# Performance work log

Hardware: AMD Instinct MI355X
Metric: run time of the kernel (lower is better)

## Reference

```python
import jax, jax.numpy as jnp
from jax import lax

D_MODEL = 2048
BATCH = 1
SEQ = 8192
DEPTH = 2

GRID_W = 64
CTX_LEN = 256
HEAD_DIM = 128
N_HEADS = D_MODEL // HEAD_DIM
NA_HEADS = N_HEADS // 2
NA_WIN_H = 8
NA_WIN_W = 16
SW_HEADS = N_HEADS - NA_HEADS
SW_KV_HEADS = 2
SW_RADIUS = 128
GQA_HEADS = N_HEADS
GQA_KV_HEADS = 4
BLOCK = 128
D_FF = ((8 * D_MODEL // 3 + 255) // 256) * 256
MACARON_WEIGHT = 0.5
ROPE_THETA = 10000.0
EPS = 1e-6
NEG_INF = -1e30
N_MOD = 9
N_EVEN = (DEPTH + 1) // 2
N_ODD = DEPTH // 2
AB_IN = (NA_HEADS + SW_HEADS + 2 * NA_HEADS + 2 * SW_KV_HEADS) * HEAD_DIM
C_IN = (GQA_HEADS + 2 * GQA_KV_HEADS) * HEAD_DIM
ATTN_SCALE = HEAD_DIM ** -0.5


def rms_norm(x, g):
    xf = x.astype(jnp.float32)
    y = xf * lax.rsqrt(jnp.mean(xf * xf, axis=-1, keepdims=True) + EPS)
    return (y * g.astype(jnp.float32)).astype(x.dtype)


def modulate(x, g, shift, scale):
    return rms_norm(x, g) * (1 + scale) + shift


def heads(t, n):
    return t.reshape(t.shape[:-1] + (n, HEAD_DIM))


def swiglu(h, w_gate, w_up, w_down):
    return (jax.nn.silu(h @ w_gate) * (h @ w_up)) @ w_down


def axial_rope_tables(n_tokens):
    t = jnp.arange(n_tokens)
    row = (t // GRID_W).astype(jnp.float32)
    col = (t % GRID_W).astype(jnp.float32)
    axis_dim = HEAD_DIM // 2
    inv = ROPE_THETA ** (-jnp.arange(0, axis_dim, 2, dtype=jnp.float32) / axis_dim)
    ang = jnp.concatenate([row[:, None] * inv, col[:, None] * inv], axis=-1)
    return jnp.cos(ang), jnp.sin(ang)


def apply_rope(x, cos, sin):
    x1, x2 = jnp.split(x.astype(jnp.float32), 2, axis=-1)
    c = cos[None, :, None, :]
    s = sin[None, :, None, :]
    return jnp.concatenate([x1 * c - x2 * s, x1 * s + x2 * c], axis=-1).astype(x.dtype)


def ctx_self_attention(q, k, v, sink=None):
    B, L, Hq, d = q.shape
    Hk = k.shape[2]
    G = Hq // Hk
    qg = q.reshape(B, L, Hk, G, d)
    s = jnp.einsum('blkgd,bmkd->bkglm', qg, k).astype(jnp.float32) * ATTN_SCALE
    if sink is not None:
        sk = jnp.broadcast_to(sink.reshape(Hk, G)[None, :, :, None, None].astype(jnp.float32), s.shape[:-1] + (1,))
        s = jnp.concatenate([s, sk], axis=-1)
    p = jax.nn.softmax(s, axis=-1)[..., :L].astype(v.dtype)
    o = jnp.einsum('bkglm,bmkd->blkgd', p, v)
    return o.reshape(B, L, Hq * d)


def neighbourhood_attention(q, k, v, kc, vc, rel_bias):
    B, S, H, d = q.shape
    rows = S // GRID_W
    wh = min(NA_WIN_H, rows)
    ww = NA_WIN_W
    n_win = wh * ww
    col = jnp.arange(GRID_W)
    cs = jnp.clip(col - ww // 2, 0, GRID_W - ww)
    col_idx = cs[:, None] + jnp.arange(ww)[None, :]
    dc = col_idx - col[:, None]

    def row_block(r):
        rs = jnp.clip(r - wh // 2, 0, rows - wh)
        row_idx = rs + jnp.arange(wh)
        dr = row_idx - r
        tok = (row_idx[None, :, None] * GRID_W + col_idx[:, None, :]).reshape(GRID_W, n_win)
        kw = jnp.take(k, tok, axis=1)
        vw = jnp.take(v, tok, axis=1)
        qr = lax.dynamic_slice_in_dim(q, r * GRID_W, GRID_W, axis=1)
        bias = rel_bias[:, dr[None, :, None] + NA_WIN_H - 1, dc[:, None, :] + NA_WIN_W - 1]
        bias = bias.reshape(H, GRID_W, n_win).astype(jnp.float32)
        s_win = jnp.einsum('bqhd,bqnhd->bhqn', qr, kw).astype(jnp.float32) * ATTN_SCALE + bias[None]
        s_ctx = jnp.einsum('bqhd,bmhd->bhqm', qr, kc).astype(jnp.float32) * ATTN_SCALE
        p = jax.nn.softmax(jnp.concatenate([s_win, s_ctx], axis=-1), axis=-1).astype(v.dtype)
        return (jnp.einsum('bhqn,bqnhd->bqhd', p[..., :n_win], vw)
                + jnp.einsum('bhqm,bmhd->bqhd', p[..., n_win:], vc))

    out = lax.map(row_block, jnp.arange(rows))
    return out.transpose(1, 0, 2, 3, 4).reshape(B, S, H * d)


def sliding_window_attention(q, k, v, kc, vc, sink):
    B, S, Hq, d = q.shape
    Hk = k.shape[2]
    G = Hq // Hk
    L = kc.shape[1]
    nb = S // BLOCK
    pad = ((0, 0), (BLOCK, BLOCK), (0, 0), (0, 0))

    def bands(t):
        tp = jnp.pad(t, pad).reshape(B, nb + 2, BLOCK, Hk, d)
        return jnp.concatenate([tp[:, :-2], tp[:, 1:-1], tp[:, 2:]], axis=2)

    kb = bands(k)
    vb = bands(v)
    qb = q.reshape(B, nb, BLOCK, Hk, G, d)
    s_win = jnp.einsum('bnikgd,bnjkd->bnkgij', qb, kb).astype(jnp.float32) * ATTN_SCALE
    i = jnp.arange(BLOCK)[:, None]
    j = jnp.arange(3 * BLOCK)[None, :]
    rel = j - BLOCK - i
    kpos = jnp.arange(nb)[:, None] * BLOCK - BLOCK + jnp.arange(3 * BLOCK)[None, :]
    valid = (jnp.abs(rel) <= SW_RADIUS)[None] & ((kpos >= 0) & (kpos < S))[:, None, :]
    s_win = jnp.where(valid[None, :, None, None], s_win, NEG_INF)
    s_ctx = jnp.einsum('bnikgd,bmkd->bnkgim', qb, kc).astype(jnp.float32) * ATTN_SCALE
    s_sink = jnp.broadcast_to(sink.reshape(Hk, G)[None, None, :, :, None, None].astype(jnp.float32),
                              s_win.shape[:-1] + (1,))
    p = jax.nn.softmax(jnp.concatenate([s_win, s_ctx, s_sink], axis=-1), axis=-1).astype(v.dtype)
    nw = 3 * BLOCK
    o = (jnp.einsum('bnkgij,bnjkd->bnikgd', p[..., :nw], vb)
         + jnp.einsum('bnkgim,bmkd->bnikgd', p[..., nw:nw + L], vc))
    return o.reshape(B, S, Hq * d)


def dense_block_attention(q, k, v, kc, vc):
    B, S, Hq, d = q.shape
    Hk = k.shape[2]
    G = Hq // Hk
    nb = S // BLOCK
    kk = jnp.concatenate([k, kc], axis=1)
    vv = jnp.concatenate([v, vc], axis=1)
    qb = q.reshape(B, nb, BLOCK, Hk, G, d).transpose(1, 0, 2, 3, 4, 5)

    def blk(qi):
        s = jnp.einsum('bikgd,bjkd->bkgij', qi, kk).astype(jnp.float32) * ATTN_SCALE
        p = jax.nn.softmax(s, axis=-1).astype(vv.dtype)
        return jnp.einsum('bkgij,bjkd->bikgd', p, vv)

    o = lax.map(blk, qb)
    return o.transpose(1, 0, 2, 3, 4, 5).reshape(B, S, Hq * d)


def mixer_na_sw(h, hc, w_in, w_out, na_qg, na_kg, rel_bias, sw_qg, sw_kg, sink, cos, sin, with_ctx):
    qa_d = NA_HEADS * HEAD_DIM
    q_d = qa_d + SW_HEADS * HEAD_DIM
    kva = NA_HEADS * HEAD_DIM
    kvb = SW_KV_HEADS * HEAD_DIM

    def q_split(p):
        qa = rms_norm(heads(p[..., :qa_d], NA_HEADS), na_qg)
        qb = rms_norm(heads(p[..., qa_d:], SW_HEADS), sw_qg)
        return qa, qb

    def kv_split(p):
        ka = rms_norm(heads(p[..., :kva], NA_HEADS), na_kg)
        va = heads(p[..., kva:2 * kva], NA_HEADS)
        kb = rms_norm(heads(p[..., 2 * kva:2 * kva + kvb], SW_KV_HEADS), sw_kg)
        vb = heads(p[..., 2 * kva + kvb:], SW_KV_HEADS)
        return ka, va, kb, vb

    p = h @ w_in
    qa, qb = q_split(p[..., :q_d])
    ka, va, kb, vb = kv_split(p[..., q_d:])
    qb = apply_rope(qb, cos, sin)
    kb = apply_rope(kb, cos, sin)
    ka_c, va_c, kb_c, vb_c = kv_split(hc @ w_in[:, q_d:])
    o_a = neighbourhood_attention(qa, ka, va, ka_c, va_c, rel_bias)
    o_b = sliding_window_attention(qb, kb, vb, kb_c, vb_c, sink)
    out = jnp.concatenate([o_a, o_b], axis=-1) @ w_out
    out_c = None
    if with_ctx:
        qa_c, qb_c = q_split(hc @ w_in[:, :q_d])
        out_c = jnp.concatenate([ctx_self_attention(qa_c, ka_c, va_c),
                                 ctx_self_attention(qb_c, kb_c, vb_c, sink)], axis=-1) @ w_out
    return out, out_c


def mixer_gqa(h, hc, w_in, w_out, q_gain, k_gain, cos, sin, with_ctx):
    qd = GQA_HEADS * HEAD_DIM
    kd = GQA_KV_HEADS * HEAD_DIM
    p = h @ w_in
    q = apply_rope(rms_norm(heads(p[..., :qd], GQA_HEADS), q_gain), cos, sin)
    k = apply_rope(rms_norm(heads(p[..., qd:qd + kd], GQA_KV_HEADS), k_gain), cos, sin)
    v = heads(p[..., qd + kd:], GQA_KV_HEADS)
    pc = hc @ w_in[:, qd:]
    kc = rms_norm(heads(pc[..., :kd], GQA_KV_HEADS), k_gain)
    vc = heads(pc[..., kd:], GQA_KV_HEADS)
    out = dense_block_attention(q, k, v, kc, vc) @ w_out
    out_c = None
    if with_ctx:
        qc = rms_norm(heads(hc @ w_in[:, :qd], GQA_HEADS), q_gain)
        out_c = ctx_self_attention(qc, kc, vc) @ w_out
    return out, out_c


def setup_inputs(seed: int = 0) -> dict:
    key = jax.random.key(seed)
    ks = jax.random.split(key, 24)
    f32 = jnp.float32
    nrm = lambda k, shape, s: jax.random.normal(k, shape, f32) * s
    gain = lambda k, shape: 1.0 + 0.02 * jax.random.normal(k, shape, f32)
    return {
        'x': nrm(ks[0], (BATCH, SEQ, D_MODEL), 1.0),
        'c': nrm(ks[1], (BATCH, D_MODEL), 1.0),
        'ctx': nrm(ks[2], (BATCH, CTX_LEN, D_MODEL), 1.0),
        'c_ctx': nrm(ks[3], (D_MODEL,), 1.0),
        'adaln_w': nrm(ks[4], (DEPTH, D_MODEL, N_MOD * D_MODEL), 0.5 * D_MODEL ** -0.5),
        'adaln_b': nrm(ks[5], (DEPTH, N_MOD * D_MODEL), 0.02),
        'norm_g': gain(ks[6], (DEPTH, 3, D_MODEL)),
        'ffn_w_gate': nrm(ks[7], (DEPTH, 2, D_MODEL, D_FF), D_MODEL ** -0.5),
        'ffn_w_up': nrm(ks[8], (DEPTH, 2, D_MODEL, D_FF), D_MODEL ** -0.5),
        'ffn_w_down': nrm(ks[9], (DEPTH, 2, D_FF, D_MODEL), D_FF ** -0.5),
        'ab_w_in': nrm(ks[10], (N_EVEN, D_MODEL, AB_IN), D_MODEL ** -0.5),
        'ab_w_out': nrm(ks[11], (N_EVEN, N_HEADS * HEAD_DIM, D_MODEL), (N_HEADS * HEAD_DIM) ** -0.5),
        'na_q_gain': gain(ks[12], (N_EVEN, HEAD_DIM)),
        'na_k_gain': gain(ks[13], (N_EVEN, HEAD_DIM)),
        'na_rel_bias': nrm(ks[14], (N_EVEN, NA_HEADS, 2 * NA_WIN_H - 1, 2 * NA_WIN_W - 1), 0.1),
        'sw_q_gain': gain(ks[15], (N_EVEN, HEAD_DIM)),
        'sw_k_gain': gain(ks[16], (N_EVEN, HEAD_DIM)),
        'sw_sink': nrm(ks[17], (N_EVEN, SW_HEADS), 0.5),
        'gqa_w_in': nrm(ks[18], (N_ODD, D_MODEL, C_IN), D_MODEL ** -0.5),
        'gqa_w_out': nrm(ks[19], (N_ODD, GQA_HEADS * HEAD_DIM, D_MODEL), (GQA_HEADS * HEAD_DIM) ** -0.5),
        'gqa_q_gain': gain(ks[20], (N_ODD, HEAD_DIM)),
        'gqa_k_gain': gain(ks[21], (N_ODD, HEAD_DIM)),
    }


def reference(x, c, ctx, c_ctx, adaln_w, adaln_b, norm_g, ffn_w_gate, ffn_w_up, ffn_w_down,
              ab_w_in, ab_w_out, na_q_gain, na_k_gain, na_rel_bias, sw_q_gain, sw_k_gain, sw_sink,
              gqa_w_in, gqa_w_out, gqa_q_gain, gqa_k_gain):
    S = x.shape[1]
    cos, sin = axial_rope_tables(S)
    xc = ctx
    for i in range(DEPTH):
        with_ctx = i < DEPTH - 1
        m = [t[:, None, :] for t in jnp.split(jax.nn.silu(c) @ adaln_w[i] + adaln_b[i], N_MOD, axis=-1)]
        mc = jnp.split(jax.nn.silu(c_ctx) @ adaln_w[i] + adaln_b[i], N_MOD, axis=-1)
        wa = (ffn_w_gate[i, 0], ffn_w_up[i, 0], ffn_w_down[i, 0])
        x = x + MACARON_WEIGHT * m[2] * swiglu(modulate(x, norm_g[i, 0], m[0], m[1]), *wa)
        xc = xc + MACARON_WEIGHT * mc[2] * swiglu(modulate(xc, norm_g[i, 0], mc[0], mc[1]), *wa)
# ... rest of the reference not shown
```

## Files before the change

kernel.hip:

```cpp
#include <hip/hip_runtime.h>
#include <hip/hip_cooperative_groups.h>
#include <cstdio>
#include <cstdint>
namespace cg = cooperative_groups;

#ifndef REPMASK
#define REPMASK 0
#endif
#ifndef MK_MULTI
#define MK_MULTI 0
#endif

constexpr int SEQ = 8192, CTXL = 256, MT = SEQ + CTXL, DM = 2048, FF = 5632, NMODV = 9 * DM;
constexpr int AB_IN = 4608, C_IN = 3072, GRIDW = 64;
constexpr float EPS = 1e-6f;
constexpr int NPHASE = 21;
constexpr int NSPLIT_DOWN = 22, NT_SPLIT_DOWN = 4;
constexpr int NSPLIT_OUT = 16, NT_SPLIT_OUT = 2;

constexpr size_t MiB = 1u << 20;
constexpr size_t WS_MOD = 0;
constexpr size_t WS_BAR = 512 * 1024, BAR_BYTES = 16384;
constexpr size_t WS_XC = 1 * MiB;
constexpr size_t WS_PART = 4 * MiB;
// ... 14 lines not shown
constexpr int XCH_OFF = 131072;
constexpr int MISC_OFF = 141312;

typedef unsigned short bf16_t;
typedef short bf16x8 __attribute__((ext_vector_type(8)));
typedef short s16x4 __attribute__((ext_vector_type(4)));
typedef float f32x4 __attribute__((ext_vector_type(4)));
typedef float f32x2 __attribute__((ext_vector_type(2)));
typedef float f32x16 __attribute__((ext_vector_type(16)));
typedef unsigned u32x4 __attribute__((ext_vector_type(4)));
typedef unsigned u32x2 __attribute__((ext_vector_type(2)));
#define LAS __attribute__((address_space(3)))

__device__ __forceinline__ unsigned cvt_pk_bf16(float lo, float hi) { unsigned r; asm volatile("v_cvt_pk_bf16_f32 %0, %1, %2" : "=v"(r) : "v"(lo), "v"(hi)); return r; }
__device__ __forceinline__ int TID() { int t = threadIdx.x; asm volatile("" : "+v"(t)); return t; }
__device__ __forceinline__ int BID() { int b = blockIdx.x; asm volatile("" : "+s"(b)); return b; }
__device__ __forceinline__ float bf2f(unsigned short b) { return __uint_as_float(((unsigned)b) << 16); }
__device__ __forceinline__ float wave_sum(float v) {
#pragma unroll
    for (int o = 1; o < 64; o <<= 1) v += __shfl_xor(v, o);
    return v;
}

namespace pg8 {
constexpr int BM = 256, BK = 64, HALF = 128, HTB = HALF * BK * 2, STAGE_BYTES = 8 * HTB, NXCD = 8, WGM = 8;
__host__ __device__ __forceinline__ int lds_byte(int r, int c) { const int st = (r >> 4) * 2 + (c >> 5), rr = r & 15, cc = c & 31, ob = rr * 64 + cc * 2; return st * 1024 + (ob ^ (((ob >> 9) & 1) << 5)); }
__host__ __device__ __forceinline__ void stage_rc(int b, int& R, int& C) { const int st = b / 1024, sb = b % 1024, swz = sb ^ (((sb >> 9) & 1) << 5); R = (st >> 1) * 16 + swz / 64; C = (st & 1) * 32 + (swz % 64) / 2; }
__host__ __device__ __forceinline__ int perm32(int rho) { const int n = rho >> 4, i = rho & 15; return 8 * (i >> 2) + 4 * n + (i & 3); }

__host__ __device__ __forceinline__ int permrope(int s) { return 64 * ((s >> 4) & 1) + 16 * (s >> 5) + (s & 15); }
struct Unit { int pm, pn, k0, nt, split; };
struct Gemm { const bf16_t* A; const bf16_t* Bt; int K; };

struct Sched {
    int nM, nN, nwg, G, c, nt_full, nsplit_units, split_nt, split_pm;
    __device__ __forceinline__ void init(int nM_, int nN_, int K, int G_, int c_, int nsplit, int snt, int spm) {
        nM = nM_; nN = nN_; nwg = nM * nN; G = G_; c = c_; nt_full = K / BK; nsplit_units = nsplit * nN_; split_nt = snt; split_pm = spm; }
    __device__ __forceinline__ bool next(int i, Unit& u) const {
        const long L = (long)i * G + c;
        const bool reg = L < nwg; const int s = reg ? 0 : (int)(L - nwg);
        if (!reg && s >= nsplit_units) return false;
        int wgid = reg ? (int)L : 0; { const int q = nwg / NXCD, r = nwg % NXCD, xcd = wgid % NXCD, off = wgid / NXCD; wgid = (xcd < r ? xcd * (q + 1) : r * (q + 1) + (xcd - r) * q) + off; }
        const int nig = WGM * nN, gid = wgid / nig, fm = gid * WGM, gsz = (nM - fm) < WGM ? (nM - fm) : WGM;
        const int pm_r = fm + ((wgid % nig) % gsz), pn_r = (wgid % nig) / gsz;
        const int pn_s = s % nN, sp_s = s / nN;
        u.pm = __builtin_amdgcn_readfirstlane(reg ? pm_r : split_pm); u.pn = __builtin_amdgcn_readfirstlane(reg ? pn_r : pn_s);
        u.split = __builtin_amdgcn_readfirstlane(reg ? -1 : sp_s); u.k0 = __builtin_amdgcn_readfirstlane(reg ? 0 : sp_s * split_nt); u.nt = __builtin_amdgcn_readfirstlane(reg ? nt_full : split_nt);
        return true;
    }
};

__device__ __forceinline__ float silu_mul(float g, float u) { const float e = __builtin_amdgcn_exp2f(-g * 1.4426950408889634f); return g * __builtin_amdgcn_rcpf(1.0f + e) * u; }
struct EpiSwiGLU {
    static constexpr int PERM = 1;
    bf16_t* O; int ldc;
    __device__ __forceinline__ void operator()(const f32x4 (&acc)[2][2][4][2], const Unit& u, int wr, int wc, int fr, int fq) const {
        asm volatile("" : "+v"(fr), "+v"(fq));
        const int row0 = u.pm * BM + wr * 64 + fr; const int col0 = u.pn * HALF + wc * 32 + 8 * fq;
#pragma unroll
        for (int ai = 0; ai < 2; ++ai)
#pragma unroll
            for (int m = 0; m < 4; ++m) { bf16_t* rowp = O + (size_t)(row0 + ai * HALF + m * 16) * ldc + col0;
                const f32x4 g0 = acc[ai][0][m][0], g1 = acc[ai][0][m][1], u0 = acc[ai][1][m][0], u1 = acc[ai][1][m][1];
                u32x4 w; w.x = cvt_pk_bf16(silu_mul(g0[0], u0[0]), silu_mul(g0[1], u0[1])); w.y = cvt_pk_bf16(silu_mul(g0[2], u0[2]), silu_mul(g0[3], u0[3]));
                w.z = cvt_pk_bf16(silu_mul(g1[0], u1[0]), silu_mul(g1[1], u1[1])); w.w = cvt_pk_bf16(silu_mul(g1[2], u1[2]), silu_mul(g1[3], u1[3]));
                *(u32x4*)rowp = w; }
    }
};
struct EpiResid {
    static constexpr int PERM = 0;
    const float* Xs; float* X; const float* gate; float coef; float* part;
    __device__ __forceinline__ void operator()(const f32x4 (&acc)[2][2][4][2], const Unit& u, int wr, int wc, int fr, int fq) const {
        asm volatile("" : "+v"(fr), "+v"(fq));
        const int col0 = u.pn * BM + wc * 32 + 4 * fq;
        if (u.split < 0) {
            f32x4 gv[2][2];
#pragma unroll
            for (int bj = 0; bj < 2; ++bj)
#pragma unroll
                for (int n = 0; n < 2; ++n) gv[bj][n] = *(const f32x4*)(gate + col0 + bj * HALF + n * 16) * coef;
#pragma unroll
            for (int ai = 0; ai < 2; ++ai)
#pragma unroll
                for (int m = 0; m < 4; ++m) { const size_t roff = (size_t)(u.pm * BM + ai * HALF + wr * 64 + m * 16 + fr) * DM + col0; float* rowp = X + roff; const float* rows = Xs + roff;
#pragma unroll
                    for (int bj = 0; bj < 2; ++bj)
#pragma unroll
                        for (int n = 0; n < 2; ++n) { *(f32x4*)(rowp + bj * HALF + n * 16) = *(const f32x4*)(rows + bj * HALF + n * 16) + gv[bj][n] * acc[ai][bj][m][n]; }
                    asm volatile("" ::: "memory"); }
        } else {
            float* base = part + (size_t)u.split * 256 * DM;
#pragma unroll
            for (int ai = 0; ai < 2; ++ai)
#pragma unroll
                for (int m = 0; m < 4; ++m) { float* rowp = base + (size_t)(ai * HALF + wr * 64 + m * 16 + fr) * DM + col0;
#pragma unroll
                    for (int bj = 0; bj < 2; ++bj)
#pragma unroll
                        for (int n = 0; n < 2; ++n) *(f32x4*)(rowp + bj * HALF + n * 16) = acc[ai][bj][m][n]; }
        }
    }
};

struct EpiQK {
    static constexpr int PERM = 2;
    bf16_t* O; int ldc; int layer; const float* g0; const float* g1; const float* g2; const float* g3; LAS float* xch;
    __device__ __forceinline__ void operator()(const f32x4 (&acc)[2][2][4][2], const Unit& u, int wr, int wc, int fr, int fq) const {
        asm volatile("" : "+v"(fr), "+v"(fq));
        const int pn = u.pn;
        const float* const q0 = g0; const float* const q1 = g1; const float* const q2 = g2; const float* const q3 = g3; const int lay = layer;
        const int kind0 = (pn < 4) ? 1 : ((pn < 8) ? 2 : ((pn < 12) ? 1 : ((pn == 16) ? 2 : 0))), kind1 = (pn < 10) ? 2 : 0;
        const float* const gain0 = (pn < 4) ? q0 : ((pn < 8) ? q1 : ((pn < 12) ? q2 : q3)); const float* const gain1 = (pn < 8) ? q0 : q1;
        const int kind = lay == 0 ? kind0 : kind1; const float* const gain = lay == 0 ? gain0 : gain1;
        const bool latent = u.pm < SEQ / 256;
        const int dl = 16 * wc + 4 * fq;
        bf16_t* obase = O + (size_t)(u.pm * BM + wr * 64 + fr) * ldc + pn * BM + dl;
        if (kind == 0) {
#pragma unroll
            for (int ai = 0; ai < 2; ++ai)
#pragma unroll
                for (int m = 0; m < 4; ++m)
#pragma unroll
                    for (int bj = 0; bj < 2; ++bj) { bf16_t* p = obase + (size_t)(ai * HALF + m * 16) * ldc + bj * HALF; const f32x4 x1 = acc[ai][bj][m][0], x2 = acc[ai][bj][m][1];
                        u32x2 w1, w2; w1.x = cvt_pk_bf16(x1[0], x1[1]); w1.y = cvt_pk_bf16(x1[2], x1[3]); w2.x = cvt_pk_bf16(x2[0], x2[1]); w2.y = cvt_pk_bf16(x2[2], x2[3]);
                        *(u32x2*)p = w1; *(u32x2*)(p + 64) = w2; }
            return;
        }
        LAS float* xr = xch + ((wr * 128 + fr) * 8 + wc);
#pragma unroll
        for (int ai = 0; ai < 2; ++ai)
#pragma unroll
            for (int m = 0; m < 4; ++m)
#pragma unroll
                for (int bj = 0; bj < 2; ++bj) { const f32x4 x1 = acc[ai][bj][m][0], x2 = acc[ai][bj][m][1];
                    float s = (x1[0] * x1[0] + x1[1] * x1[1]) + (x1[2] * x1[2] + x1[3] * x1[3]) + (x2[0] * x2[0] + x2[1] * x2[1]) + (x2[2] * x2[2] + x2[3] * x2[3]);
                    s += __shfl_xor(s, 16); s += __shfl_xor(s, 32);
                    if (fq == 0) xr[(ai * 64 + m * 16) * 8 + bj * 4] = s; }
        asm volatile("s_waitcnt lgkmcnt(0)" ::: "memory"); __builtin_amdgcn_s_barrier(); asm volatile("" ::: "memory");
        const f32x4 ga = *(const f32x4*)(gain + dl), gb = *(const f32x4*)(gain + 64 + dl);
        const bool rope = (kind == 2) && latent;
        float inv[4];
#pragma unroll
        for (int j = 0; j < 4; ++j) inv[j] = exp2f(-(float)((dl + j) & 31) * (13.287712379549449f / 32.0f)) * 0.15915494309189535f;
#pragma unroll
        for (int ai = 0; ai < 2; ++ai)
#pragma unroll
            for (int m = 0; m < 4; ++m) {
                const int row = u.pm * BM + ai * HALF + wr * 64 + m * 16 + fr;
                float cs[4], sn[4];
#pragma unroll
                for (int j = 0; j < 4; ++j) { cs[j] = 1.f; sn[j] = 0.f; }
                if (rope) { const float pos = (wc < 2) ? (float)(row >> 6) : (float)(row & 63);
#pragma unroll
                    for (int j = 0; j < 4; ++j) { float rv = pos * inv[j]; rv -= floorf(rv); sn[j] = __builtin_amdgcn_sinf(rv); cs[j] = __builtin_amdgcn_cosf(rv); } }
#pragma unroll
                for (int bj = 0; bj < 2; ++bj) {
                    const f32x4 pr = *(const LAS f32x4*)(xch + ((wr * 128 + ai * 64 + m * 16 + fr) * 8 + bj * 4));
                    const float rstd = 1.0f / sqrtf(((pr[0] + pr[1]) + (pr[2] + pr[3])) * (1.0f / 128.0f) + EPS);
                    const f32x4 x1 = acc[ai][bj][m][0] * rstd * ga, x2 = acc[ai][bj][m][1] * rstd * gb;
                    float y1[4], y2[4];
#pragma unroll
                    for (int j = 0; j < 4; ++j) { y1[j] = x1[j] * cs[j] - x2[j] * sn[j]; y2[j] = x1[j] * sn[j] + x2[j] * cs[j]; }
                    bf16_t* p = obase + (size_t)(ai * HALF + m * 16) * ldc + bj * HALF;
                    u32x2 w1, w2; w1.x = cvt_pk_bf16(y1[0], y1[1]); w1.y = cvt_pk_bf16(y1[2], y1[3]); w2.x = cvt_pk_bf16(y2[0], y2[1]); w2.y = cvt_pk_bf16(y2[2], y2[3]);
                    *(u32x2*)p = w1; *(u32x2*)(p + 64) = w2; }
            }
    }
};

template <class Epi, bool ALIGN_EPI, bool SP2>
__device__ __forceinline__ void gemm_phase(LAS unsigned char* lds, const Gemm g, const Sched& S, const Epi& E) {
// ... 302 lines not shown
#undef SWAIT
#undef RESC
#undef ROW0
}
#undef KSWZ
#undef SBAR
}

struct Args { const float* in[22]; float* out; unsigned char* ws; int ph_lo, ph_hi; };
#define CAS __attribute__((address_space(4)))
__device__ __forceinline__ const float* INP(int i) { const CAS char* k = (const CAS char*)__builtin_amdgcn_kernarg_segment_ptr(); asm volatile("" : "+s"(k)); return *(const float* const CAS*)(k + 8 * i); }
__device__ __forceinline__ float* OUTP() { const CAS char* k = (const CAS char*)__builtin_amdgcn_kernarg_segment_ptr(); asm volatile("" : "+s"(k)); return *(float* const CAS*)(k + 8 * 22); }
__device__ __forceinline__ unsigned char* WSP() { const CAS char* k = (const CAS char*)__builtin_amdgcn_kernarg_segment_ptr(); asm volatile("" : "+s"(k)); return *(unsigned char* const CAS*)(k + 8 * 23); }
enum { I_X = 0, I_C, I_CTX, I_CCTX, I_ADAW, I_ADAB, I_NORMG, I_WG, I_WU, I_WD, I_ABIN, I_ABOUT, I_NAQG, I_NAKG, I_NABIAS, I_SWQG, I_SWKG, I_SINK, I_GIN, I_GOUT, I_GQG, I_GKG };

__device__ __forceinline__ unsigned f2bf(float f) { unsigned u = __builtin_bit_cast(unsigned, f); return (u + 0x7fffu + ((u >> 16) & 1u)) >> 16; }
__device__ __forceinline__ unsigned pk2(float lo, float hi) { return f2bf(lo) | (f2bf(hi) << 16); }
__device__ __forceinline__ void transpose_item(const float* __restrict__ W, int K, int N, bf16_t* WT, int mode, LAS float* scr, int item, int lane) {
    const int nblk = N / 32, kb = item / nblk, nb = item % nblk, k0 = 64 * kb, n0 = 32 * nb;
#pragma unroll 8
    for (int i = 0; i < 32; ++i) { const int kk = 2 * i + (lane >> 5); scr[kk * 33 + (lane & 31)] = W[(size_t)(k0 + kk) * N + n0 + (lane & 31)]; }
    asm volatile("s_waitcnt lgkmcnt(0)" ::: "memory");
    const int c = lane & 7;
    const int rbase = (mode == 0) ? n0 : ((n0 >> 7) * 256 + (n0 & 127) + (mode == 2 ? 128 : 0));
#pragma unroll
    for (int j = 0; j < 4; ++j) { const int n = (lane >> 3) + 8 * j; const LAS float* s = scr + (8 * c) * 33 + n;
        u32x4 o; o.x = pk2(s[0 * 33], s[1 * 33]); o.y = pk2(s[2 * 33], s[3 * 33]); o.z = pk2(s[4 * 33], s[5 * 33]); o.w = pk2(s[6 * 33], s[7 * 33]);
        *(u32x4*)(WT + (size_t)(rbase + n) * K + k0 + 8 * c) = o; }
    asm volatile("s_waitcnt lgkmcnt(0)" ::: "memory");
}
__device__ __forceinline__ void phase0(const Args& a, unsigned char* lds_g, int G) {
    const int tid = TID(), lane = tid & 63, wave = tid >> 6; const int bid = BID();
    float* sc = (float*)lds_g;
    float* red = sc + 4096;
    for (int i = tid; i < DM; i += 512) { const float c = INP(I_C)[i]; sc[i] = c / (1.0f + __expf(-c)); const float cc = INP(I_CCTX)[i]; sc[DM + i] = cc / (1.0f + __expf(-cc)); }
    __syncthreads();
    float* mod = (float*)(WSP() + WS_MOD);
    for (int unit = bid; unit < 256; unit += G) {
        const int layer = unit >> 7, col0 = (unit & 127) * 144;
        f32x4 a1 = {0.f, 0.f, 0.f, 0.f}, a2 = {0.f, 0.f, 0.f, 0.f};
        if (lane < 36) {
            const float* W = INP(I_ADAW) + (size_t)layer * DM * NMODV + col0 + 4 * lane;
            for (int k = wave * 256; k < wave * 256 + 256; k += 8) {
                f32x4 w[8];
#pragma unroll
                for (int q = 0; q < 8; ++q) w[q] = __builtin_nontemporal_load((const f32x4*)(W + (size_t)(k + q) * NMODV));
#pragma unroll
                for (int q = 0; q < 8; ++q) { a1 += w[q] * sc[k + q]; a2 += w[q] * sc[DM + k + q]; }
            }
#pragma unroll
            for (int e = 0; e < 4; ++e) { red[(wave * 2 + 0) * 144 + 4 * lane + e] = a1[e]; red[(wave * 2 + 1) * 144 + 4 * lane + e] = a2[e]; }
        }
        __syncthreads();
        if (tid < 288) { const int v = tid / 144, j = tid % 144; float s = INP(I_ADAB)[layer * NMODV + col0 + j];
#pragma unroll
            for (int w = 0; w < 8; ++w) s += red[(w * 2 + v) * 144 + j];
            mod[(size_t)(layer * 2 + v) * NMODV + col0 + j] = s; }
        __syncthreads();
    }
    LAS float* scr = (LAS float*)((LAS unsigned char*)lds_g + wave * 16384);
    const int gw = bid * 8 + wave, NGW = G * 8;
    constexpr int I_GU1 = (DM / 64) * (FF / 32);
    constexpr int I_D1 = (FF / 64) * (DM / 32);
    constexpr int I_GU = 8 * I_GU1, I_D = 4 * I_D1, I_ABI = (DM / 64) * (AB_IN / 32), I_SQ = (DM / 64) * (DM / 32), I_GI = (DM / 64) * (C_IN / 32);
    constexpr int NITEMS = I_GU + I_D + I_ABI + I_SQ + I_GI + I_SQ;
    bf16_t* wgu = (bf16_t*)(WSP() + WS_WGU); bf16_t* wd = (bf16_t*)(WSP() + WS_WD);
    for (int it = gw; it < NITEMS; it += NGW) {
        int r = it;
        if (r < I_GU) { const int q = r / I_GU1, lf = q >> 1, gu = q & 1; r -= q * I_GU1;
            transpose_item((gu ? INP(I_WU) : INP(I_WG)) + (size_t)lf * DM * FF, DM, FF, wgu + (size_t)lf * WGU_ELEMS, 1 + gu, scr, r, lane); continue; }
        r -= I_GU;
        if (r < I_D) { const int lf = r / I_D1; r -= lf * I_D1; transpose_item(INP(I_WD) + (size_t)lf * FF * DM, FF, DM, wd + (size_t)lf * WD_ELEMS, 0, scr, r, lane); continue; }
        r -= I_D;
        if (r < I_ABI) { transpose_item(INP(I_ABIN), DM, AB_IN, (bf16_t*)(WSP() + WS_WABIN), 0, scr, r, lane); continue; }
        r -= I_ABI;
        if (r < I_SQ) { transpose_item(INP(I_ABOUT), DM, DM, (bf16_t*)(WSP() + WS_WABOUT), 0, scr, r, lane); continue; }
        r -= I_SQ;
        if (r < I_GI) { transpose_item(INP(I_GIN), DM, C_IN, (bf16_t*)(WSP() + WS_WGIN), 0, scr, r, lane); continue; }
        r -= I_GI;
        transpose_item(INP(I_GOUT), DM, DM, (bf16_t*)(WSP() + WS_WGOUT), 0, scr, r, lane);
    }
}

__device__ __forceinline__ void modulate_phase(const float* xsrc, float* xcopy, const float* csrc, float* cdst, const float* part, int nsplit, const float* cgate, float ccoef,
                                               const float* g, const float* shift_l, const float* scale_l, const float* shift_c, const float* scale_c, bf16_t* h, int nrows, int G) {
    const int tid = TID(), lane = tid & 63, wave = tid >> 6;
    const int gw = BID() * 8 + wave, NGW = G * 8;
    for (int row = gw; row < nrows; row += NGW) {
        const bool isctx = row >= SEQ;
        f32x4 v[8];
        if (!isctx) {
            const f32x4* xr = (const f32x4*)(xsrc + (size_t)row * DM) + lane;
#pragma unroll
            for (int j = 0; j < 8; ++j) v[j] = xr[64 * j];
            if (xcopy) { f32x4* xo = (f32x4*)(xcopy + (size_t)row * DM) + lane;
#pragma unroll
                for (int j = 0; j < 8; ++j) xo[64 * j] = v[j]; }
        } else {
            const int r = row - SEQ;
            const f32x4* xr = (const f32x4*)(csrc + (size_t)r * DM) + lane;
#pragma unroll
            for (int j = 0; j < 8; ++j) v[j] = xr[64 * j];
            if (nsplit > 0) {
                f32x4 s[8];
#pragma unroll
                for (int j = 0; j < 8; ++j) s[j] = (f32x4){0.f, 0.f, 0.f, 0.f};
                for (int sp = 0; sp < nsplit; ++sp) { const f32x4* pr = (const f32x4*)(part + ((size_t)sp * 256 + r) * DM) + lane;
#pragma unroll
                    for (int j = 0; j < 8; ++j) s[j] += pr[64 * j]; }
#pragma unroll
                for (int j = 0; j < 8; ++j) { const f32x4 gt = *((const f32x4*)cgate + lane + 64 * j); v[j] += ccoef * gt * s[j]; }
            }
            if (cdst) { f32x4* xo = (f32x4*)(cdst + (size_t)r * DM) + lane;
#pragma unroll
                for (int j = 0; j < 8; ++j) xo[64 * j] = v[j]; }
        }
        float ss = 0.f;
#pragma unroll
        for (int j = 0; j < 8; ++j) ss += (v[j].x * v[j].x + v[j].y * v[j].y) + (v[j].z * v[j].z + v[j].w * v[j].w);
        const float rstd = 1.0f / sqrtf(wave_sum(ss) * (1.0f / DM) + EPS);
        const f32x4* sh = (const f32x4*)(isctx ? shift_c : shift_l) + lane; const f32x4* scl = (const f32x4*)(isctx ? scale_c : scale_l) + lane;
        const f32x4* gg = (const f32x4*)g + lane;
        u32x2* ho = (u32x2*)(h + (size_t)row * DM) + lane;
#pragma unroll
        for (int j = 0; j < 8; ++j) { const f32x4 y = (v[j] * rstd) * gg[64 * j]; const f32x4 z = y * (scl[64 * j] + 1.0f) + sh[64 * j];
            u32x2 w; w.x = cvt_pk_bf16(z.x, z.y); w.y = cvt_pk_bf16(z.z, z.w); ho[64 * j] = w; }
    }
}

__device__ __forceinline__ void attn_phase0(const Args& a, unsigned char* lds_g, int G) {
    bf16_t* P = (bf16_t*)(WSP() + WS_P); bf16_t* O = (bf16_t*)(WSP() + WS_O);
    float* biasL = (float*)(lds_g + att::BIAS_OFF);
    const int tid0 = TID();
    for (int un = BID(); un < 528; un += G) {
        att::UnitP u; u.ldq = AB_IN; u.ldk = AB_IN; u.ldo = DM; u.sink_l2e = -INFINITY;
        if (un < 256) {
            const int h = un & 7, qb = un >> 3;
            for (int i = tid0; i < 465; i += 512) biasL[i] = INP(I_NABIAS)[h * 465 + i] * att::INV_SCALE;
            __syncthreads();
            u.Q = P + (size_t)(256 * qb) * AB_IN + h * 128; u.K = P + (16 + h) * 128; u.V = P + (24 + h) * 128; u.O = O + (size_t)(256 * qb) * DM + h * 128;
            u.NT = 16; u.base_row = 0; u.qb = qb;
            att::attn_unit<att::NA, 1>(u, (char*)lds_g);
        } else if (un < 512) {
            const int hq = (un - 256) & 7, qb = (un - 256) >> 3, kvh = hq >> 2;
            u.Q = P + (size_t)(256 * qb) * AB_IN + (8 + hq) * 128; u.K = P + (32 + kvh) * 128; u.V = P + (34 + kvh) * 128; u.O = O + (size_t)(256 * qb) * DM + (8 + hq) * 128;
            u.NT = 12; u.base_row = 0; u.qb = qb; u.sink_l2e = INP(I_SINK)[hq] * 1.4426950408889634f;
            att::attn_unit<att::SW, 1>(u, (char*)lds_g);
        } else {
            const int hh = un - 512;
            u.Q = P + (size_t)SEQ * AB_IN + hh * 128; u.O = O + (size_t)SEQ * DM + hh * 128;
            const bool nah = hh < 8; const int hq = nah ? 0 : hh - 8, kvh = hq >> 2;
            const int kslot = nah ? 16 + hh : 32 + kvh, vslot = nah ? 24 + hh : 34 + kvh;
            u.K = P + kslot * 128; u.V = P + vslot * 128;
            const float sk = INP(I_SINK)[hq] * 1.4426950408889634f; u.sink_l2e = nah ? -INFINITY : sk;
            u.NT = 4; u.base_row = SEQ; u.qb = 0;
            att::attn_unit<att::DENSE, 2>(u, (char*)lds_g);
        }
    }
}
__device__ __forceinline__ void attn_phase1(const Args& a, unsigned char* lds_g, int G) {
    bf16_t* P = (bf16_t*)(WSP() + WS_P); bf16_t* O = (bf16_t*)(WSP() + WS_O);
    const int bid = BID();
    for (int i = 0;; ++i) {
        int un;
        if ((G & 7) == 0) { const int x = bid & 7, j = (bid >> 3) + i * (G >> 3); if (j >= 64) break; un = x * 64 + j; }
        else { un = bid + i * G; if (un >= 512) break; }
        const int h = un >> 5, qb = un & 31, kvh = h >> 2;
        att::UnitP u; u.ldq = C_IN; u.ldk = C_IN; u.ldo = DM; u.sink_l2e = -INFINITY;
        u.Q = P + (size_t)(256 * qb) * C_IN + h * 128; u.K = P + (16 + kvh) * 128; u.V = P + (20 + kvh) * 128; u.O = O + (size_t)(256 * qb) * DM + h * 128;
        u.NT = MT / 64; u.base_row = 0; u.qb = qb;
        att::attn_unit<att::DENSE, 2>(u, (char*)lds_g);
    }
}

#define XB_TMO      128
#define XB_XCNT(j)  (256  + 64 * (j))
#define XB_XSUB(j)  (1280 + 64 * (j))
#define XB_XGEN(j)  (2304 + 64 * (j))
#define XB_TOP      3328
#define XB_TOPGEN   3392
#define XCD_BAR_WORDS 3456
#define XB_SPIN_CAP (1u << 18)
__device__ __forceinline__ unsigned xb_ld(unsigned* p)              { return __hip_atomic_load(p, __ATOMIC_RELAXED, __HIP_MEMORY_SCOPE_AGENT); }
__device__ __forceinline__ unsigned xb_add(unsigned* p, unsigned v) { return __hip_atomic_fetch_add(p, v, __ATOMIC_RELAXED, __HIP_MEMORY_SCOPE_AGENT); }
__device__ __forceinline__ unsigned xb_xcc_id() { return (unsigned)__builtin_amdgcn_s_getreg((3 << 11) | 20) & 0xFu; }
#define XB_SPIN(cond, bar) do { unsigned _sp = 0; while (cond) { __builtin_amdgcn_s_sleep(1); \
    if ((++_sp & 255u) == 0u) { if (xb_ld(&(bar)[XB_TMO])) break; if (_sp > XB_SPIN_CAP) { atomicAdd(&(bar)[XB_TMO], 1u); break; } } } } while (0)
struct XcdBarrier { unsigned* bar; unsigned x; volatile LAS unsigned* st; };
__device__ __forceinline__ XcdBarrier xcd_barrier_post(unsigned* bar, volatile LAS unsigned* st) {
    XcdBarrier b; b.bar = bar; b.x = xb_xcc_id(); b.st = st;
    if (threadIdx.x == 0) (void)xb_add(&bar[XB_XCNT(b.x)], 1u);
    return b;
}
__device__ __forceinline__ void xcd_barrier_complete(unsigned* bar, unsigned x, unsigned& nloc, unsigned& nx) {
    const unsigned G = gridDim.x * gridDim.y * gridDim.z;
    unsigned sum, cnt, mine, sp = 0u;
    for (;;) {
        sum = 0u; cnt = 0u; mine = 0u;
#pragma unroll
        for (unsigned j = 0; j < 16; ++j) { const unsigned c = xb_ld(&bar[XB_XCNT(j)]); sum += c; cnt += (c > 0u) ? 1u : 0u; mine = (j == x) ? c : mine; }
        if (sum == G) break;
        __builtin_amdgcn_s_sleep(1);
        if ((++sp & 255u) == 0u) { if (xb_ld(&bar[XB_TMO])) break; if (sp > XB_SPIN_CAP) { atomicAdd(&bar[XB_TMO], 1u); break; } }
    }
    nloc = mine > 0u ? mine : 1u; nx = cnt > 0u ? cnt : 1u;
}
__device__ __forceinline__ void xcd_barrier(const XcdBarrier& b) {
    asm volatile("s_waitcnt vmcnt(0)" ::: "memory");
    __syncthreads();
    if (threadIdx.x == 0) {
        unsigned* bar = b.bar;
        __builtin_amdgcn_s_waitcnt(0);
        unsigned nloc = b.st[0], nx = b.st[1];
        if (nloc == 0u) { xcd_barrier_complete(bar, b.x, nloc, nx); b.st[0] = nloc; b.st[1] = nx; }
        const unsigned old = xb_add(&bar[XB_XSUB(b.x)], 1u);
        const unsigned gen = old / nloc;
        if (old + 1u == (gen + 1u) * nloc) {
            __builtin_amdgcn_fence(__ATOMIC_RELEASE, "agent");
            asm volatile("s_waitcnt vmcnt(0)" ::: "memory");
            const unsigned og = xb_add(&bar[XB_TOP], 1u);
            const unsigned tg = og / nx;
            if (og + 1u == (tg + 1u) * nx) xb_add(&bar[XB_TOPGEN], 1u);
            else XB_SPIN(xb_ld(&bar[XB_TOPGEN]) == tg, bar);
            __builtin_amdgcn_fence(__ATOMIC_ACQUIRE, "agent");
            xb_add(&bar[XB_XGEN(b.x)], 1u);
            asm volatile("s_waitcnt vmcnt(0)" ::: "memory");
        } else {
            XB_SPIN(xb_ld(&bar[XB_XGEN(b.x)]) == gen, bar);
            __builtin_amdgcn_fence(__ATOMIC_ACQUIRE, "agent");
            asm volatile("s_waitcnt vmcnt(0)" ::: "memory");
        }
    }
    __syncthreads();
}

__global__ void __launch_bounds__(512, 2) mk_fwd(Args a) {
    extern __shared__ __attribute__((aligned(16))) unsigned char lds[];
    cg::grid_group grid = cg::this_grid();
    const int G = gridDim.x;
    LAS unsigned char* lds3 = (LAS unsigned char*)lds;
    volatile LAS unsigned* misc = (volatile LAS unsigned*)(lds3 + MISC_OFF);
    if (threadIdx.x < 2) misc[threadIdx.x] = 0u;
    __syncthreads();
    XcdBarrier bar = xcd_barrier_post((unsigned*)(WSP() + WS_BAR), misc);
    float* mod = (float*)(WSP() + WS_MOD);
    float* xc = (float*)(WSP() + WS_XC); float* part = (float*)(WSP() + WS_PART);
    bf16_t* H = (bf16_t*)(WSP() + WS_H); bf16_t* O = (bf16_t*)(WSP() + WS_O); bf16_t* P = (bf16_t*)(WSP() + WS_P); bf16_t* A = (bf16_t*)(WSP() + WS_A);
    for (int ph = a.ph_lo; ph < a.ph_hi; ++ph) {
        if (ph == 0) { phase0(a, lds, G); if (REPMASK & 1) { __syncthreads(); phase0(a, lds, G); } }
        else {
            const int layer = (ph - 1) / 10, sub = (ph - 1) % 10;
            const float* mL = mod + (size_t)(layer * 2 + 0) * NMODV; const float* mC = mod + (size_t)(layer * 2 + 1) * NMODV;
            const bool with_ctx = layer == 0;
            if (sub == 0 || sub == 3 || sub == 7) {
                const int k = sub == 0 ? 0 : (sub == 3 ? 1 : 2);
                const bool first = (ph == 1);
                const float* xsrc = (ph <= 3) ? INP(I_X) : OUTP(); float* xcopy = nullptr;
                const float* csrc = first ? INP(I_CTX) : xc;
                const bool upd_prev = (sub == 0 && layer == 1);
                const int nsplit = (upd_prev || sub == 3) ? NSPLIT_DOWN : ((sub == 7) ? NSPLIT_OUT : 0);
                const float* cgate = upd_prev ? (mod + (size_t)(0 * 2 + 1) * NMODV + 8 * DM) : (sub == 3 ? mC + 2 * DM : mC + 5 * DM);
                const float ccoef = (sub == 7) ? 1.0f : 0.5f;
                const int nrows = (sub == 7 && !with_ctx) ? SEQ : MT;
                modulate_phase(xsrc, xcopy, csrc, xc, part, nsplit, cgate, ccoef, INP(I_NORMG) + (size_t)(layer * 3 + k) * DM,
                               mL + (3 * k) * DM, mL + (3 * k + 1) * DM, mC + (3 * k) * DM, mC + (3 * k + 1) * DM, H, nrows, G);
                if (REPMASK & 64) modulate_phase(xsrc, nullptr, xc, nullptr, part, 0, cgate, ccoef, INP(I_NORMG) + (size_t)(layer * 3 + k) * DM,
                               mL + (3 * k) * DM, mL + (3 * k + 1) * DM, mC + (3 * k) * DM, mC + (3 * k + 1) * DM, H, nrows, G);
            } else if (sub == 1 || sub == 8) {
                const int f = sub == 1 ? 0 : 1; const int nM = (f == 1 && !with_ctx) ? SEQ / 256 : MT / 256;
                pg8::Gemm g{H, (const bf16_t*)(WSP() + WS_WGU) + (size_t)(layer * 2 + f) * WGU_ELEMS, DM};
                pg8::Sched S; S.init(nM, 2 * FF / 256, DM, G, BID(), 0, 0, 0);
                pg8::EpiSwiGLU E{A, FF};
                pg8::gemm_phase<pg8::EpiSwiGLU, true, true>(lds3, g, S, E);
                if (REPMASK & 2) pg8::gemm_phase<pg8::EpiSwiGLU, true, true>(lds3, g, S, E);
            } else if (sub == 2 || sub == 9) {
                const int f = sub == 2 ? 0 : 1; const bool ctxrows = !(f == 1 && !with_ctx);
                pg8::Gemm g{A, (const bf16_t*)(WSP() + WS_WD) + (size_t)(layer * 2 + f) * WD_ELEMS, FF};
                pg8::Sched S; S.init(SEQ / 256, DM / 256, FF, G, BID(), ctxrows ? NSPLIT_DOWN : 0, NT_SPLIT_DOWN, SEQ / 256);
                pg8::EpiResid E{(ph == 3) ? INP(I_X) : (const float*)OUTP(), OUTP(), mL + (f == 0 ? 2 : 8) * DM, 0.5f, part};
                pg8::gemm_phase<pg8::EpiResid, true, true>(lds3, g, S, E);
                if (REPMASK & 256) { pg8::EpiResid E2{(const float*)P, (float*)P, mL + (f == 0 ? 2 : 8) * DM, 0.5f, part}; pg8::gemm_phase<pg8::EpiResid, true, true>(lds3, g, S, E2); }
            } else if (sub == 4) {
                const int N = layer == 0 ? AB_IN : C_IN;
                pg8::Gemm g{H, (const bf16_t*)(WSP() + (layer == 0 ? WS_WABIN : WS_WGIN)), DM};
                pg8::Sched S; S.init(MT / 256, N / 256, DM, G, BID(), 0, 0, 0);
                pg8::EpiQK E{P, N, layer, layer == 0 ? INP(I_NAQG) : INP(I_GQG), layer == 0 ? INP(I_SWQG) : INP(I_GKG), INP(I_NAKG), INP(I_SWKG), (LAS float*)(lds3 + XCH_OFF)};
                pg8::gemm_phase<pg8::EpiQK, true, true>(lds3, g, S, E);
                if (REPMASK & 16) pg8::gemm_phase<pg8::EpiQK, true, true>(lds3, g, S, E);
            }
            else if (sub == 5) { if (layer == 0) { attn_phase0(a, lds, G); if (REPMASK & 32) attn_phase0(a, lds, G); } else { attn_phase1(a, lds, G); if (REPMASK & 4) attn_phase1(a, lds, G); } }
            else if (sub == 6) {
                pg8::Gemm g{O, (const bf16_t*)(WSP() + (layer == 0 ? WS_WABOUT : WS_WGOUT)), DM};
                pg8::Sched S; S.init(SEQ / 256, DM / 256, DM, G, BID(), with_ctx ? NSPLIT_OUT : 0, NT_SPLIT_OUT, SEQ / 256);
                pg8::EpiResid E{OUTP(), OUTP(), mL + 5 * DM, 1.0f, part};
                pg8::gemm_phase<pg8::EpiResid, true, true>(lds3, g, S, E);
                if (REPMASK & 512) { pg8::EpiResid E2{(const float*)A, (float*)A, mL + 5 * DM, 1.0f, part}; pg8::gemm_phase<pg8::EpiResid, true, true>(lds3, g, S, E2); }
            }
        }
        if (ph + 1 < a.ph_hi) {
            if (a.ph_lo < 0) grid.sync(); else xcd_barrier(bar);
            if (REPMASK & 8) xcd_barrier(bar); }
    }
}

extern "C" void kernel_launch(void* const* d_in, const int* in_sizes, int n_in, void* d_out, int out_size, void* d_ws, size_t ws_size, hipStream_t stream) {
    static int grid = 0;
    if (grid == 0) {
        if (n_in != 22 || out_size != SEQ * DM || ws_size < WS_END) { fprintf(stderr, "kernel_launch: unexpected shapes (n_in %d out %d ws %zu)\n", n_in, out_size, ws_size); grid = -1; return; }
        int dev = 0, cus = 0, per_cu = 0;
        hipGetDevice(&dev); hipDeviceGetAttribute(&cus, hipDeviceAttributeMultiprocessorCount, dev);
        if (hipFuncSetAttribute((const void*)mk_fwd, hipFuncAttributeMaxDynamicSharedMemorySize, LDS_BYTES) != hipSuccess) { fprintf(stderr, "kernel_launch: hipFuncSetAttribute failed\n"); grid = -1; return; }
        if (hipOccupancyMaxActiveBlocksPerMultiprocessor(&per_cu, (const void*)mk_fwd, 512, LDS_BYTES) != hipSuccess || per_cu < 1) { fprintf(stderr, "kernel_launch: occupancy query gave %d\n", per_cu); per_cu = 1; }
        (void)hipGetLastError();
        grid = cus * per_cu;
        if (grid > 256) grid = 256;
    }
    if (grid < 0) return;
    if (hipMemsetAsync((char*)d_ws + WS_BAR, 0, BAR_BYTES, stream) != hipSuccess) { fprintf(stderr, "kernel_launch: memset failed\n"); return; }
    Args a{};
    for (int i = 0; i < 22; ++i) a.in[i] = (const float*)d_in[i];
    a.out = (float*)d_out; a.ws = (unsigned char*)d_ws;
#if MK_MULTI
    for (int p = 0; p < NPHASE; ++p) { a.ph_lo = p; a.ph_hi = p + 1; hipLaunchKernelGGL(mk_fwd, dim3(grid), dim3(512), LDS_BYTES, stream, a); }
#else
    a.ph_lo = 0; a.ph_hi = NPHASE;
    void* args[] = {&a};
    hipError_t e = hipLaunchCooperativeKernel((const void*)mk_fwd, dim3(grid), dim3(512), args, LDS_BYTES, stream);
    if (e != hipSuccess) fprintf(stderr, "cooperative launch failed: %s (grid %d)\n", hipGetErrorString(e), grid);
#endif
}
```

Baseline: 3.806 ms.

## Parallelize context split-K reduction across block waves and batch residual epilogue loads

The modulate phase now handles the 256 context rows one per block instead of one per wave. The 8 waves split the split-K partial sums between them and combine them through LDS, with a block-wide RMS reduction. Before, a single wave serially summed up to 22 partial slices per context row, which made a long tail. The residual epilogue is also reordered so all Xs loads for four row groups are issued before the stores, giving more memory-level parallelism. This costs extra register pressure and several __syncthreads per context row.

Result: no change. 3.758 ms (-1.3%).

```diff
diff --git a/kernel.hip b/kernel.hip
--- a/kernel.hip
+++ b/kernel.hip
@@ -120,11 +120,20 @@
 #pragma unroll
             for (int ai = 0; ai < 2; ++ai)
 #pragma unroll
-                for (int m = 0; m < 4; ++m) { const size_t roff = (size_t)(u.pm * BM + ai * HALF + wr * 64 + m * 16 + fr) * DM + col0; float* rowp = X + roff; const float* rows = Xs + roff;
-#pragma unroll
-                    for (int bj = 0; bj < 2; ++bj)
-#pragma unroll
-                        for (int n = 0; n < 2; ++n) { *(f32x4*)(rowp + bj * HALF + n * 16) = *(const f32x4*)(rows + bj * HALF + n * 16) + gv[bj][n] * acc[ai][bj][m][n]; }
+                for (int mh = 0; mh < 1; ++mh) {
+                    f32x4 xv[4][2][2];
+#pragma unroll
+                    for (int mm = 0; mm < 4; ++mm) { const int m = mh * 4 + mm; const float* rows = Xs + (size_t)(u.pm * BM + ai * HALF + wr * 64 + m * 16 + fr) * DM + col0;
+#pragma unroll
+                        for (int bj = 0; bj < 2; ++bj)
+#pragma unroll
+                            for (int n = 0; n < 2; ++n) xv[mm][bj][n] = *(const f32x4*)(rows + bj * HALF + n * 16); }
+#pragma unroll
+                    for (int mm = 0; mm < 4; ++mm) { const int m = mh * 4 + mm; float* rowp = X + (size_t)(u.pm * BM + ai * HALF + wr * 64 + m * 16 + fr) * DM + col0;
+#pragma unroll
+                        for (int bj = 0; bj < 2; ++bj)
+#pragma unroll
+                            for (int n = 0; n < 2; ++n) *(f32x4*)(rowp + bj * HALF + n * 16) = xv[mm][bj][n] + gv[bj][n] * acc[ai][bj][m][n]; }
                     asm volatile("" ::: "memory"); }
         } else {
             float* base = part + (size_t)u.split * 256 * DM;
@@ -593,44 +602,53 @@
     }
 }
 
-__device__ __forceinline__ void modulate_phase(const float* xsrc, float* xcopy, const float* csrc, float* cdst, const float* part, int nsplit, const float* cgate, float ccoef,
-                                               const float* g, const float* shift_l, const float* scale_l, const float* shift_c, const float* scale_c, bf16_t* h, int nrows, int G) {
+__device__ __forceinline__ void modulate_phase(const float* xsrc, const float* csrc, float* cdst, const float* part, int nsplit, const float* cgate, float ccoef,
+                                               const float* g, const float* shift_l, const float* scale_l, const float* shift_c, const float* scale_c, bf16_t* h, int nrows, int G, unsigned char* lds_g) {
     const int tid = TID(), lane = tid & 63, wave = tid >> 6;
-    const int gw = BID() * 8 + wave, NGW = G * 8;
-    for (int row = gw; row < nrows; row += NGW) {
-        const bool isctx = row >= SEQ;
+    const int bid = BID();
+    if (nrows > SEQ) {
+        float* red = (float*)lds_g;
+        float* ssl = red + 8 * DM;
+        for (int r = bid; r < CTXL; r += G) {
+            f32x4 s[8];
+#pragma unroll
+            for (int j = 0; j < 8; ++j) s[j] = (f32x4){0.f, 0.f, 0.f, 0.f};
+            for (int sp = wave; sp < nsplit; sp += 8) { const f32x4* pr = (const f32x4*)(part + ((size_t)sp * 256 + r) * DM) + lane;
+#pragma unroll
+                for (int j = 0; j < 8; ++j) s[j] += pr[64 * j]; }
+#pragma unroll
+            for (int j = 0; j < 8; ++j) *((f32x4*)(red + wave * DM) + lane + 64 * j) = s[j];
+            __syncthreads();
+            const int col = wave * 256 + 4 * lane;
+            f32x4 t = *(const f32x4*)(red + col);
+#pragma unroll
+            for (int w = 1; w < 8; ++w) t += *(const f32x4*)(red + w * DM + col);
+            f32x4 v = *(const f32x4*)(csrc + (size_t)r * DM + col);
+            if (nsplit > 0) v += ccoef * (*(const f32x4*)(cgate + col)) * t;
+            *(f32x4*)(cdst + (size_t)r * DM + col) = v;
+            const float ssw = wave_sum((v.x * v.x + v.y * v.y) + (v.z * v.z + v.w * v.w));
+            if (lane == 0) ssl[wave] = ssw;
+            __syncthreads();
+            float ss = 0.f;
+#pragma unroll
+            for (int w = 0; w < 8; ++w) ss += ssl[w];
+            const float rstd = 1.0f / sqrtf(ss * (1.0f / DM) + EPS);
+            const f32x4 y = (v * rstd) * (*(const f32x4*)(g + col)); const f32x4 z = y * (*(const f32x4*)(scale_c + col) + 1.0f) + *(const f32x4*)(shift_c + col);
+            u32x2 w2; w2.x = cvt_pk_bf16(z.x, z.y); w2.y = cvt_pk_bf16(z.z, z.w); *(u32x2*)(h + (size_t)(SEQ + r) * DM + col) = w2;
+            __syncthreads();
+        }
+    }
+    const int gw = bid * 8 + wave, NGW = G * 8;
+    for (int row = gw; row < SEQ; row += NGW) {
         f32x4 v[8];
-        if (!isctx) {
-            const f32x4* xr = (const f32x4*)(xsrc + (size_t)row * DM) + lane;
-#pragma unroll
-            for (int j = 0; j < 8; ++j) v[j] = xr[64 * j];
-            if (xcopy) { f32x4* xo = (f32x4*)(xcopy + (size_t)row * DM) + lane;
-#pragma unroll
-                for (int j = 0; j < 8; ++j) xo[64 * j] = v[j]; }
-        } else {
-            const int r = row - SEQ;
-            const f32x4* xr = (const f32x4*)(csrc + (size_t)r * DM) + lane;
-#pragma unroll
-            for (int j = 0; j < 8; ++j) v[j] = xr[64 * j];
-            if (nsplit > 0) {
-                f32x4 s[8];
-#pragma unroll
-                for (int j = 0; j < 8; ++j) s[j] = (f32x4){0.f, 0.f, 0.f, 0.f};
-                for (int sp = 0; sp < nsplit; ++sp) { const f32x4* pr = (const f32x4*)(part + ((size_t)sp * 256 + r) * DM) + lane;
-#pragma unroll
-                    for (int j = 0; j < 8; ++j) s[j] += pr[64 * j]; }
-#pragma unroll
-                for (int j = 0; j < 8; ++j) { const f32x4 gt = *((const f32x4*)cgate + lane + 64 * j); v[j] += ccoef * gt * s[j]; }
-            }
-            if (cdst) { f32x4* xo = (f32x4*)(cdst + (size_t)r * DM) + lane;
-#pragma unroll
-                for (int j = 0; j < 8; ++j) xo[64 * j] = v[j]; }
-        }
+        const f32x4* xr = (const f32x4*)(xsrc + (size_t)row * DM) + lane;
+#pragma unroll
+        for (int j = 0; j < 8; ++j) v[j] = xr[64 * j];
         float ss = 0.f;
 #pragma unroll
         for (int j = 0; j < 8; ++j) ss += (v[j].x * v[j].x + v[j].y * v[j].y) + (v[j].z * v[j].z + v[j].w * v[j].w);
         const float rstd = 1.0f / sqrtf(wave_sum(ss) * (1.0f / DM) + EPS);
-        const f32x4* sh = (const f32x4*)(isctx ? shift_c : shift_l) + lane; const f32x4* scl = (const f32x4*)(isctx ? scale_c : scale_l) + lane;
+        const f32x4* sh = (const f32x4*)shift_l + lane; const f32x4* scl = (const f32x4*)scale_l + lane;
         const f32x4* gg = (const f32x4*)g + lane;
         u32x2* ho = (u32x2*)(h + (size_t)row * DM) + lane;
 #pragma unroll
@@ -766,17 +784,15 @@
             if (sub == 0 || sub == 3 || sub == 7) {
                 const int k = sub == 0 ? 0 : (sub == 3 ? 1 : 2);
                 const bool first = (ph == 1);
-                const float* xsrc = (ph <= 3) ? INP(I_X) : OUTP(); float* xcopy = nullptr;
+                const float* xsrc = (ph <= 3) ? INP(I_X) : OUTP();
                 const float* csrc = first ? INP(I_CTX) : xc;
                 const bool upd_prev = (sub == 0 && layer == 1);
                 const int nsplit = (upd_prev || sub == 3) ? NSPLIT_DOWN : ((sub == 7) ? NSPLIT_OUT : 0);
                 const float* cgate = upd_prev ? (mod + (size_t)(0 * 2 + 1) * NMODV + 8 * DM) : (sub == 3 ? mC + 2 * DM : mC + 5 * DM);
                 const float ccoef = (sub == 7) ? 1.0f : 0.5f;
                 const int nrows = (sub == 7 && !with_ctx) ? SEQ : MT;
-                modulate_phase(xsrc, xcopy, csrc, xc, part, nsplit, cgate, ccoef, INP(I_NORMG) + (size_t)(layer * 3 + k) * DM,
-                               mL + (3 * k) * DM, mL + (3 * k + 1) * DM, mC + (3 * k) * DM, mC + (3 * k + 1) * DM, H, nrows, G);
-                if (REPMASK & 64) modulate_phase(xsrc, nullptr, xc, nullptr, part, 0, cgate, ccoef, INP(I_NORMG) + (size_t)(layer * 3 + k) * DM,
-                               mL + (3 * k) * DM, mL + (3 * k + 1) * DM, mC + (3 * k) * DM, mC + (3 * k + 1) * DM, H, nrows, G);
+                modulate_phase(xsrc, csrc, xc, part, nsplit, cgate, ccoef, INP(I_NORMG) + (size_t)(layer * 3 + k) * DM,
+                               mL + (3 * k) * DM, mL + (3 * k + 1) * DM, mC + (3 * k) * DM, mC + (3 * k + 1) * DM, H, nrows, G, lds);
             } else if (sub == 1 || sub == 8) {
                 const int f = sub == 1 ? 0 : 1; const int nM = (f == 1 && !with_ctx) ? SEQ / 256 : MT / 256;
                 pg8::Gemm g{H, (const bf16_t*)(WSP() + WS_WGU) + (size_t)(layer * 2 + f) * WGU_ELEMS, DM};
```
